# Kernel tuning notes

Measured on AMD Instinct MI355X. Metric: run time of the kernel, lower is better.

Reference implementation:

```python
import math
import jax, jax.numpy as jnp
from jax import lax
import numpy as np

D_MODEL = 2048
BATCH = 4
SEQ = 4096
DEPTH = 4

MIX_WIDTH = D_MODEL // 2
N_BRANCH = 4
Q_BLOCK = 128
DA_QK_DIM = 64
DA_V_DIM = 2 * DA_QK_DIM
DA_HEADS = MIX_WIDTH // DA_V_DIM
HG_DK = 128
HG_DV = 128
HG_HEADS = MIX_WIDTH // HG_DK
HG_CHUNK = 64
RW_HEAD = 64
RW_HEADS = MIX_WIDTH // RW_HEAD
RW_W_RANK = 64
RW_A_RANK = 64
RW_V_RANK = 32
RW_LN_EPS = 64e-5
SB_DIM = 128
SB_HEADS = MIX_WIDTH // SB_DIM
REL_BUCKETS = 32
REL_MAX_DIST = 128
LN_EPS = 1e-5
RMS_EPS = 1e-6
DEEPNORM_ALPHA = (2 * DEPTH) ** 0.25
DEEPNORM_BETA = (8 * DEPTH) ** -0.25

RW_MIX = 3 * MIX_WIDTH + RW_W_RANK + RW_A_RANK
COL_SIZES = (
    DA_HEADS * 2 * DA_QK_DIM, DA_HEADS * 2 * DA_QK_DIM, DA_HEADS * DA_V_DIM, MIX_WIDTH,
    HG_HEADS * HG_DK, HG_HEADS * HG_DK, HG_HEADS * HG_DV, MIX_WIDTH,
    RW_MIX, MIX_WIDTH,
    SB_HEADS * SB_DIM, SB_HEADS * SB_DIM, SB_HEADS * SB_DIM, MIX_WIDTH,
    N_BRANCH * D_MODEL,
)
IN_COLS = sum(COL_SIZES)
SPLIT_POINTS = tuple(int(c) for c in np.cumsum(COL_SIZES)[:-1])
RW_SPLITS = (MIX_WIDTH, 2 * MIX_WIDTH, 3 * MIX_WIDTH, 3 * MIX_WIDTH + RW_W_RANK)
MERGE_SPLITS = tuple(D_MODEL * i for i in range(1, N_BRANCH))


def layer_norm(x, g, b, eps=LN_EPS):
    xf = x.astype(jnp.float32)
    mu = jnp.mean(xf, -1, keepdims=True)
    var = jnp.mean(jnp.square(xf - mu), -1, keepdims=True)
    return ((xf - mu) * lax.rsqrt(var + eps) * g + b).astype(x.dtype)


def rms_norm(x, g, eps=RMS_EPS):
    xf = x.astype(jnp.float32)
    return (xf * lax.rsqrt(jnp.mean(xf * xf, -1, keepdims=True) + eps) * g).astype(x.dtype)


def token_shift(z):
    return jnp.pad(z[:, :-1], ((0, 0), (1, 0), (0, 0)))


def t5_bucket(dist):
    max_exact = REL_BUCKETS // 2
    n = jnp.maximum(dist, 0)
    nf = jnp.maximum(n, 1).astype(jnp.float32)
    large = max_exact + (jnp.log(nf / max_exact) / math.log(REL_MAX_DIST / max_exact)
                         * (REL_BUCKETS - max_exact)).astype(jnp.int32)
    large = jnp.minimum(large, REL_BUCKETS - 1)
    return jnp.where(n < max_exact, n, large)


def diff_attention(q, k, v, rel_table, lam, subln_g, layer):
    B, S, H, _, Dk = q.shape
    Dv = v.shape[-1]
    lam_init = 0.8 - 0.6 * math.exp(-0.3 * layer)
    lamf = lam.astype(jnp.float32)
    lam_full = jnp.exp(jnp.sum(lamf[0] * lamf[1])) - jnp.exp(jnp.sum(lamf[2] * lamf[3])) + lam_init
    nb = S // Q_BLOCK
    qb = q.reshape(B, nb, Q_BLOCK, H, 2, Dk).transpose(1, 0, 2, 3, 4, 5)
    kpos = jnp.arange(S)
    scale = Dk ** -0.5

    def block(args):
        qi, bi = args
        qpos = bi * Q_BLOCK + jnp.arange(Q_BLOCK)
        dist = qpos[:, None] - kpos[None, :]
        bias = rel_table[t5_bucket(dist)].astype(jnp.float32).transpose(2, 0, 1)
        s = jnp.einsum('bqhmd,bkhmd->bhmqk', qi, k).astype(jnp.float32) * scale + bias[None, :, None]
        s = jnp.where((dist >= 0)[None, None, None], s, -jnp.inf)
        p = jax.nn.softmax(s, axis=-1)
        a = p[:, :, 0] - lam_full * p[:, :, 1]
        return jnp.einsum('bhqk,bkhd->bqhd', a.astype(v.dtype), v)

    o = lax.map(block, (qb, jnp.arange(nb)))
    o = o.transpose(1, 0, 2, 3, 4).reshape(B, S, H, Dv)
    o = rms_norm(o, subln_g) * (1.0 - lam_init)
    return o.reshape(B, S, H * Dv)


def hgrn2_chunked(q, log_f, k, i):
    B, S, H, Dk = q.shape
    Dv = i.shape[-1]
    nc = S // HG_CHUNK
    f32 = jnp.float32

    def to_chunks(t):
        return t.astype(f32).reshape(B, nc, HG_CHUNK, H, t.shape[-1]).transpose(1, 0, 3, 2, 4)

    causal = jnp.tril(jnp.ones((HG_CHUNK, HG_CHUNK), dtype=bool))[:, :, None]

    def step(state, xs):
        qc, lfc, kc, ic = xs
        b = jnp.cumsum(lfc, axis=2)
        inter = jnp.einsum('bhcd,bhde->bhce', qc * jnp.exp(b), state)
        diff = b[:, :, :, None, :] - b[:, :, None, :, :]
        decay = jnp.exp(jnp.where(causal, diff, -jnp.inf))
        scores = jnp.sum(qc[:, :, :, None, :] * decay * kc[:, :, None, :, :], axis=-1)
        intra = jnp.einsum('bhts,bhse->bhte', scores, ic)
        b_last = b[:, :, -1:, :]
        state = (jnp.exp(b_last[:, :, 0, :])[..., None] * state
                 + jnp.einsum('bhsd,bhse->bhde', kc * jnp.exp(b_last - b), ic))
        return state, inter + intra

    state0 = jnp.zeros((B, H, Dk, Dv), f32)
    _, o = lax.scan(step, state0, (to_chunks(q), to_chunks(log_f), to_chunks(k), to_chunks(i)))
    return o.transpose(1, 0, 3, 2, 4).reshape(B, S, H, Dv)


def rwkv7_scan(r, w, k, v, a, b):
    B, S, H, N = r.shape

    def step(state, xs):
        rt, wt, kt, vt, at, bt = xs
        sa = jnp.einsum('bhvk,bhk->bhv', state, at)
        state = state * wt[:, :, None, :] + sa[..., None] * bt[:, :, None, :] + vt[..., None] * kt[:, :, None, :]
        return state, jnp.einsum('bhvk,bhk->bhv', state, rt)

    xs = tuple(t.transpose(1, 0, 2, 3) for t in (r, w, k, v, a, b))
    _, o = lax.scan(step, jnp.zeros((B, H, N, N), jnp.float32), xs)
    return o.transpose(1, 0, 2, 3)


def rwkv7_branch(zm, zg, v_gate_logit, v_first, mu, w0, w2, a0, a2, k_k, k_a, r_k, lnx_g, lnx_b):
    B, S, _ = zm.shape
    dt = zm.dtype
    f32 = jnp.float32
    zm = (zm + (token_shift(zm) - zm) * mu).astype(f32)
    r, k, v, wd, ad = jnp.split(zm, RW_SPLITS, axis=-1)
    w_log = -jax.nn.softplus(-(w0 + jnp.tanh(wd) @ w2)) - 0.5
    decay = jnp.exp(-jnp.exp(w_log))
    a = jax.nn.sigmoid(a0 + ad @ a2)
    if v_first is None:
        v_first = v
    else:
        v = v + (v_first - v) * jax.nn.sigmoid(v_gate_logit.astype(f32))

    def hd(t):
        return t.reshape(B, S, RW_HEADS, RW_HEAD)

    kk = hd(k * k_k)
    kk = kk / jnp.maximum(jnp.sqrt(jnp.sum(kk * kk, -1, keepdims=True)), 1e-12)
    k = k * (1.0 + (a - 1.0) * k_a)
    rh, kh, vh, ah = hd(r), hd(k), hd(v), hd(a)
    o = rwkv7_scan(rh, hd(decay), kh, vh, -kk, kk * ah)
    mu_o = jnp.mean(o, -1, keepdims=True)
    var_o = jnp.mean(jnp.square(o - mu_o), -1, keepdims=True)
    g_h = lnx_g.reshape(RW_HEADS, RW_HEAD)
    b_h = lnx_b.reshape(RW_HEADS, RW_HEAD)
    o = (o - mu_o) * lax.rsqrt(var_o + RW_LN_EPS) * g_h + b_h
    o = o + jnp.sum(rh * kh * r_k, -1, keepdims=True) * vh
    y = o.reshape(B, S, MIX_WIDTH).astype(dt) * jax.nn.silu(zg)
    return y, v_first


def stick_breaking_attention(q, k, v):
    B, S, H, D = q.shape
    nb = S // Q_BLOCK
    qb = q.reshape(B, nb, Q_BLOCK, H, D).transpose(1, 0, 2, 3, 4)
    kpos = jnp.arange(S)
    scale = D ** -0.5

    def block(args):
        qi, bi = args
        qpos = bi * Q_BLOCK + jnp.arange(Q_BLOCK)
        strict = (qpos[:, None] > kpos[None, :])[None, None]
        z = jnp.einsum('bqhd,bkhd->bhqk', qi, k).astype(jnp.float32) * scale
        log_beta = jax.nn.log_sigmoid(z)
        log_keep = jnp.where(strict, jax.nn.log_sigmoid(-z), 0.0)
        between = lax.cumsum(log_keep, axis=3, reverse=True) - log_keep
        wgt = jnp.where(strict, jnp.exp(log_beta + between), 0.0)
        return jnp.einsum('bhqk,bkhd->bqhd', wgt.astype(v.dtype), v)

    o = lax.map(block, (qb, jnp.arange(nb)))
    return o.transpose(1, 0, 2, 3, 4).reshape(B, S, H * D)


def setup_inputs(seed: int = 0) -> dict:
    key = jax.random.key(seed)
    ks = jax.random.split(key, 32)
    nrm = jax.random.normal
    f32 = jnp.float32
    L1 = DEPTH - 1
    return {
        'x': nrm(ks[0], (BATCH, SEQ, D_MODEL), f32),
        'w_in': nrm(ks[1], (DEPTH, D_MODEL, IN_COLS), f32) * D_MODEL ** -0.5,
        'rel_bias': nrm(ks[2], (REL_BUCKETS, DA_HEADS), f32) * 0.5,
        'da_lambda': nrm(ks[3], (DEPTH, 4, DA_QK_DIM), f32) * 0.1,
        'da_subln': 1.0 + 0.02 * nrm(ks[4], (DEPTH, DA_V_DIM), f32),
        'hg_lower': nrm(ks[5], (DEPTH, HG_HEADS * HG_DK), f32) * 0.5,
        'hg_norm': 1.0 + 0.02 * nrm(ks[6], (DEPTH, HG_DV), f32),
        'rw_mu': jax.random.uniform(ks[7], (DEPTH, RW_MIX), f32),
        'rw_w0': jax.random.uniform(ks[8], (DEPTH, MIX_WIDTH), f32, -6.0, -1.0),
        'rw_w2': nrm(ks[9], (DEPTH, RW_W_RANK, MIX_WIDTH), f32) * 0.1 * RW_W_RANK ** -0.5,
        'rw_a0': nrm(ks[10], (DEPTH, MIX_WIDTH), f32) * 0.1,
        'rw_a2': nrm(ks[11], (DEPTH, RW_A_RANK, MIX_WIDTH), f32) * 0.5 * RW_A_RANK ** -0.5,
        'rw_v1': nrm(ks[12], (L1, D_MODEL, RW_V_RANK), f32) * D_MODEL ** -0.5,
        'rw_v_mu': jax.random.uniform(ks[13], (L1, RW_V_RANK), f32),
        'rw_v0': 1.0 + 0.1 * nrm(ks[14], (L1, MIX_WIDTH), f32),
        'rw_v2': nrm(ks[15], (L1, RW_V_RANK, MIX_WIDTH), f32) * 0.5 * RW_V_RANK ** -0.5,
        'rw_kk': 0.85 + 0.05 * nrm(ks[16], (DEPTH, MIX_WIDTH), f32),
        'rw_ka': 1.0 + 0.05 * nrm(ks[17], (DEPTH, MIX_WIDTH), f32),
        'rw_rk': nrm(ks[18], (DEPTH, RW_HEADS, RW_HEAD), f32) * 0.1,
        'rw_lnx_g': 1.0 + 0.02 * nrm(ks[19], (DEPTH, MIX_WIDTH), f32),
        'rw_lnx_b': 0.02 * nrm(ks[20], (DEPTH, MIX_WIDTH), f32),
        'w_branch': nrm(ks[21], (DEPTH, N_BRANCH, MIX_WIDTH, D_MODEL), f32) * MIX_WIDTH ** -0.5,
        'w_out': nrm(ks[22], (DEPTH, D_MODEL, D_MODEL), f32) * D_MODEL ** -0.5 * DEEPNORM_BETA,
        'ln_g': 1.0 + 0.02 * nrm(ks[23], (DEPTH, D_MODEL), f32),
        'ln_b': 0.02 * nrm(ks[24], (DEPTH, D_MODEL), f32),
    }


def reference(x, w_in, rel_bias, da_lambda, da_subln, hg_lower, hg_norm, rw_mu, rw_w0, rw_w2, rw_a0,
              rw_a2, rw_v1, rw_v_mu, rw_v0, rw_v2, rw_kk, rw_ka, rw_rk, rw_lnx_g, rw_lnx_b,
              w_branch, w_out, ln_g, ln_b):
    B, S, _ = x.shape
    f32 = jnp.float32
    lbs = jnp.cumsum(jax.nn.softmax(hg_lower.astype(f32), axis=0), axis=0)
    lbs = lbs - lbs[0:1]
    h = x
    v_first = None
    for l in range(DEPTH):
        z = h @ w_in[l]
        (a_q, a_k, a_v, a_g, h_q, h_f, h_i, h_g, r_mix, r_g,
         s_q, s_k, s_v, s_g, m_g) = jnp.split(z, SPLIT_POINTS, axis=-1)

        y_a = diff_attention(a_q.reshape(B, S, DA_HEADS, 2, DA_QK_DIM), a_k.reshape(B, S, DA_HEADS, 2, DA_QK_DIM),
                             a_v.reshape(B, S, DA_HEADS, DA_V_DIM), rel_bias, da_lambda[l], da_subln[l], l)
        y_a = y_a * jax.nn.silu(a_g)

        lb = lbs[l]
        zf = h_f.astype(f32)
# ... rest of the reference not shown
```

## Files before the change

kernel.hip:

```cpp
#ifdef EMU
#include "emu.h"
#else
#include <hip/hip_runtime.h>
#include <cstdio>
#include <cstdint>
#endif

#ifndef CFG_D_MODEL
#define CFG_D_MODEL 2048
#endif
#ifndef CFG_BATCH
#define CFG_BATCH 4
#endif
#ifndef CFG_SEQ
#define CFG_SEQ 4096
#endif
#ifndef CFG_DEPTH
#define CFG_DEPTH 4
#endif
constexpr int D = CFG_D_MODEL, NB = CFG_BATCH, S = CFG_SEQ, L = CFG_DEPTH, MIX = D / 2, M = NB * S;
constexpr int AH = MIX / 128, HH = MIX / 128, RH = MIX / 64, SH = MIX / 128;
constexpr int RW_MIX = 3 * MIX + 128;
constexpr int C_AQ = 0, C_AK = MIX, C_AV = 2 * MIX, C_AG = 3 * MIX, C_HQ = 4 * MIX, C_HF = 5 * MIX, C_HI = 6 * MIX, C_HG = 7 * MIX;
constexpr int C_RM = 8 * MIX, C_RG = C_RM + RW_MIX, C_SQ = C_RG + MIX, C_SK = C_SQ + MIX, C_SV = C_SK + MIX, C_SG = C_SV + MIX, C_MG = C_SG + MIX;
// ... 167 lines not shown
    unsigned voffA, voffB;
    { int R, C; stage_rc(tid * 16, R, C); const int Rb = Epi::PERM ? ((R & ~31) + perm32(R & 31)) : R;
      voffA = (unsigned)(R * LDA + C) * 2u; voffB = (unsigned)(Rb * LDB + C) * 2u; }
    const size_t qA = (size_t)64 * LDA * 2, qB = (size_t)64 * LDB * 2;
    const size_t kstep = (size_t)(BK * 2);
    const size_t hstepA = (size_t)HALF * LDA * 2, hstepB = (size_t)HALF * LDB * 2;
    const size_t tstepA = 2 * hstepA, tstepB = 2 * hstepB;
    const unsigned ldsw = (unsigned)wid * 1024u;
    const int aoff = lds_byte(wr * 64 + fr, fq * 8), boff = lds_byte(wc * 32 + fr, fq * 8);
#define PG8_SA(b, h) (((b) * 2 + (h)) * HTB)
#define PG8_SB(b, h) ((4 + (b) * 2 + (h)) * HTB)
#define PG8_STAGE_X(bufoff, gbase, voff, q) do { _Pragma("unroll") for (int _i = 0; _i < 2; ++_i) \
        __builtin_amdgcn_global_load_lds((const unsigned*)((const char*)(gbase) + (size_t)_i * (q) + (voff)), (PG8_LAS unsigned*)(lds + (bufoff) + ldsw + _i * 8192), 16, 0, 0); } while (0)
#define PG8_STAGE_A(bufoff, gbase) PG8_STAGE_X(bufoff, gbase, voffA, qA)
#define PG8_STAGE_B(bufoff, gbase) PG8_STAGE_X(bufoff, gbase, voffB, qB)
#define PG8_LDA(dst, b, h) do { _Pragma("unroll") for (int m = 0; m < 4; ++m) _Pragma("unroll") for (int k = 0; k < 2; ++k) dst[m][k] = *(const PG8_LAS bf16x8*)(lds + PG8_SA(b, h) + aoff + m * 2048 + k * 1024); } while (0)
#define PG8_LDB(dst, b, h) do { _Pragma("unroll") for (int n = 0; n < 2; ++n) _Pragma("unroll") for (int k = 0; k < 2; ++k) dst[n][k] = *(const PG8_LAS bf16x8*)(lds + PG8_SB(b, h) + boff + n * 2048 + k * 1024); } while (0)
#define PG8_MMA(ai, bj, At, Bt) do { __builtin_amdgcn_s_setprio(1); _Pragma("unroll") for (int m = 0; m < 4; ++m) _Pragma("unroll") for (int n = 0; n < 2; ++n) _Pragma("unroll") for (int k = 0; k < 2; ++k) \
        acc[ai][bj][m][n] = __builtin_amdgcn_mfma_f32_16x16x32_bf16(Bt[n][k], At[m][k], acc[ai][bj][m][n], 0, 0, 0); __builtin_amdgcn_s_setprio(0); } while (0)
#define PG8_WAIT_V(n) asm volatile("s_waitcnt vmcnt(" #n ")" ::: "memory")
#define PG8_WAIT_L(n) asm volatile("s_waitcnt lgkmcnt(" #n ")" ::: "memory")
#define PG8_BAR __builtin_amdgcn_s_barrier()
#define PG8_SCHED __builtin_amdgcn_sched_barrier(0)
    Unit cur, nxt; int ui = 0;
    if (!S.next(0, cur)) return;
    f32x4 acc[2][2][4][2];
#pragma unroll
    for (int a = 0; a < 2; ++a)
#pragma unroll
        for (int b = 0; b < 2; ++b)
#pragma unroll
            for (int m = 0; m < 4; ++m)
#pragma unroll
                for (int n = 0; n < 2; ++n) acc[a][b][m][n] = (f32x4){0.f, 0.f, 0.f, 0.f};
    bf16x8 At[4][2], B0[2][2], B1[2][2];
    const char* cA = (const char*)g.A + (size_t)cur.pm * tstepA + (size_t)cur.ka * 2; const char* cB = (const char*)g.Bt + (size_t)cur.pn * tstepB;
    S.a_ready(cur);
    if constexpr (SP2) {
        PG8_STAGE_B(PG8_SB(0, 0), cB); PG8_STAGE_B(PG8_SB(0, 1), cB + hstepB); PG8_STAGE_A(PG8_SA(0, 0), cA); PG8_STAGE_A(PG8_SA(0, 1), cA + hstepA);
        if (wr == 1) PG8_BAR;
        PG8_WAIT_V(2); PG8_BAR;
        PG8_STAGE_B(PG8_SB(1, 0), cB + kstep); PG8_STAGE_A(PG8_SA(1, 0), cA + kstep); PG8_STAGE_B(PG8_SB(1, 1), cB + hstepB + kstep);
        PG8_WAIT_V(6); PG8_BAR;
    } else {
        PG8_STAGE_B(PG8_SB(0, 0), cB); PG8_STAGE_A(PG8_SA(0, 0), cA); PG8_STAGE_B(PG8_SB(0, 1), cB + hstepB); PG8_STAGE_A(PG8_SA(0, 1), cA + hstepA);
        if (wr == 1) PG8_BAR;
        PG8_WAIT_V(4); PG8_BAR;
        PG8_STAGE_B(PG8_SB(1, 0), cB + kstep); PG8_STAGE_A(PG8_SA(1, 0), cA + kstep); PG8_STAGE_B(PG8_SB(1, 1), cB + hstepB + kstep);
        PG8_WAIT_V(6); PG8_BAR;
    }
    for (;;) {
        const bool has_next = S.next(ui + 1, nxt);
        const char* nA = has_next ? (const char*)g.A + (size_t)nxt.pm * tstepA + (size_t)nxt.ka * 2 : cA; const char* nB = has_next ? (const char*)g.Bt + (size_t)nxt.pn * tstepB : cB;
        for (int t = 0; t < nt; t += 2) {
            if constexpr (Epi::MIDK > 0) { if (t > 0 && (t % Epi::MIDK) == 0) E.mid(acc, cur, t / Epi::MIDK - 1, wr, wc, fr, fq); }
            const bool last = (t == nt - 2);
            const char* a1 = cA + (size_t)(t + 1) * kstep;
            const char* a2 = last ? nA : cA + (size_t)(t + 2) * kstep; const char* b2 = last ? nB : cB + (size_t)(t + 2) * kstep;
            const char* a3 = a2 + kstep; const char* b3 = b2 + kstep;
            if (last && has_next) S.a_ready(nxt);
            if constexpr (SP2) {
            PG8_LDB(B0, 0, 0); PG8_LDB(B1, 0, 1); PG8_SCHED; PG8_LDA(At, 0, 0); PG8_STAGE_A(PG8_SA(1, 1), a1 + hstepA);
            PG8_WAIT_V(8); PG8_WAIT_L(0); PG8_BAR; PG8_MMA(0, 0, At, B0); PG8_MMA(0, 1, At, B1); PG8_BAR; PG8_SCHED;
            PG8_LDA(At, 0, 1); PG8_STAGE_B(PG8_SB(0, 0), b2); PG8_STAGE_B(PG8_SB(0, 1), b2 + hstepB); PG8_STAGE_A(PG8_SA(0, 0), a2);
            PG8_WAIT_V(8); PG8_WAIT_L(0); PG8_BAR; PG8_MMA(1, 0, At, B0); PG8_MMA(1, 1, At, B1); PG8_BAR; PG8_SCHED;
            PG8_LDB(B0, 1, 0); PG8_LDB(B1, 1, 1); PG8_SCHED; PG8_LDA(At, 1, 0); PG8_STAGE_A(PG8_SA(0, 1), a2 + hstepA);
            PG8_WAIT_V(8); PG8_WAIT_L(0); PG8_BAR; PG8_MMA(0, 0, At, B0); PG8_MMA(0, 1, At, B1); PG8_BAR; PG8_SCHED;
            PG8_LDA(At, 1, 1); PG8_STAGE_B(PG8_SB(1, 0), b3); PG8_STAGE_B(PG8_SB(1, 1), b3 + hstepB); PG8_STAGE_A(PG8_SA(1, 0), a3);
            PG8_WAIT_V(8); PG8_WAIT_L(0); PG8_BAR; PG8_MMA(1, 0, At, B0); PG8_MMA(1, 1, At, B1); PG8_BAR; PG8_SCHED;
            } else {
            PG8_LDB(B0, 0, 0); PG8_SCHED; PG8_LDA(At, 0, 0); PG8_STAGE_A(PG8_SA(1, 1), a1 + hstepA);
            PG8_WAIT_L(8); PG8_BAR; PG8_WAIT_L(0); PG8_MMA(0, 0, At, B0); PG8_BAR; PG8_SCHED;
            PG8_LDB(B1, 0, 1); PG8_STAGE_B(PG8_SB(0, 0), b2);
            PG8_BAR; PG8_WAIT_L(0); PG8_MMA(0, 1, At, B1); PG8_BAR;
            PG8_LDA(At, 0, 1); PG8_STAGE_A(PG8_SA(0, 0), a2);
            PG8_BAR; PG8_WAIT_L(0); PG8_MMA(1, 0, At, B0); PG8_BAR; PG8_SCHED;
            PG8_STAGE_B(PG8_SB(0, 1), b2 + hstepB);
            PG8_WAIT_V(6); PG8_BAR; PG8_MMA(1, 1, At, B1); PG8_BAR;
            PG8_LDB(B0, 1, 0); PG8_SCHED; PG8_LDA(At, 1, 0); PG8_STAGE_A(PG8_SA(0, 1), a2 + hstepA);
            PG8_WAIT_L(8); PG8_BAR; PG8_WAIT_L(0); PG8_MMA(0, 0, At, B0); PG8_BAR; PG8_SCHED;
            PG8_LDB(B1, 1, 1); PG8_STAGE_B(PG8_SB(1, 0), b3);
            PG8_BAR; PG8_WAIT_L(0); PG8_MMA(0, 1, At, B1); PG8_BAR;
            PG8_LDA(At, 1, 1); PG8_STAGE_A(PG8_SA(1, 0), a3);
            PG8_BAR; PG8_WAIT_L(0); PG8_MMA(1, 0, At, B0); PG8_BAR; PG8_SCHED;
            PG8_STAGE_B(PG8_SB(1, 1), b3 + hstepB);
            PG8_WAIT_V(6); PG8_BAR; PG8_MMA(1, 1, At, B1); PG8_BAR;
            }
        }
        if constexpr (ALIGN_EPI) { if (wr == 0) PG8_BAR; }
        if constexpr (!Epi::AFTER_DRAIN) { E(acc, cur, wr, wc, fr, fq); S.done(cur); }
        if (!has_next) break;
#pragma unroll
        for (int a = 0; a < 2; ++a)
#pragma unroll
            for (int b = 0; b < 2; ++b)
#pragma unroll
                for (int m = 0; m < 4; ++m)
#pragma unroll
                    for (int n = 0; n < 2; ++n) acc[a][b][m][n] = (f32x4){0.f, 0.f, 0.f, 0.f};
        cur = nxt; cA = nA; cB = nB; ++ui;
        if constexpr (ALIGN_EPI) { if (wr == 1) PG8_BAR; }
    }
    PG8_WAIT_V(0);
    if constexpr (!ALIGN_EPI) { if (wr == 0) PG8_BAR; }
    PG8_BAR;
    if constexpr (Epi::AFTER_DRAIN) { E.fused(acc, cur, wr, wc, fr, fq, lds, wid, lane); S.done(cur); }
#undef PG8_SA
#undef PG8_SB
#undef PG8_STAGE_X
#undef PG8_STAGE_A
#undef PG8_STAGE_B
#undef PG8_LDA
#undef PG8_LDB
#undef PG8_MMA
#undef PG8_WAIT_V
#undef PG8_WAIT_L
#undef PG8_BAR
#undef PG8_SCHED
}
#endif
}
#ifdef EMU
#define EPI_COORDS()
#else
#define EPI_COORDS() { const int t_ = TID(); const int w_ = RFL(t_ >> 6), l_ = t_ & 63; wr = w_ >> 2; wc = w_ & 3; fr = l_ & 15; fq = l_ >> 4; }
#endif
struct EpiInproj {
    static constexpr bool PERM = true, AFTER_DRAIN = false; static constexpr int MIDK = 0;
    bf16_t* O; int ldc; bf16_t* RHO; int gate_pn0;
    DM void operator()(const f32x4 (&acc)[2][2][4][2], const pg8::Unit& u, int wr, int wc, int fr, int fq) const {
        const int row0 = u.pm * 256 + wr * 64 + fr;
        if (u.pn < gate_pn0) { const int col0 = u.pn * 256 + wc * 32 + 8 * fq;
#pragma unroll
            for (int ai = 0; ai < 2; ++ai)
#pragma unroll
                for (int m = 0; m < 4; ++m) { bf16_t* rowp = O + (size_t)(row0 + ai * 128 + m * 16) * ldc + col0;
#pragma unroll
                    for (int bj = 0; bj < 2; ++bj) { const f32x4 v0 = acc[ai][bj][m][0], v1 = acc[ai][bj][m][1];
                        u32x4 w; w.x = pk2(v0[0], v0[1]); w.y = pk2(v0[2], v0[3]); w.z = pk2(v1[0], v1[1]); w.w = pk2(v1[2], v1[3]);
                        *(u32x4*)(rowp + bj * 128) = w; } }
        } else {
            const int T = u.pn - gate_pn0, pnc = T >> 2, bjc = (T & 3) >> 1, wcc = 2 * (T & 1) + (wc >> 1), fqc = fq, nc = wc & 1;
            bf16_t* base = RHO + ((((size_t)u.pm * (D / 256) + pnc) * 4) * 8 + (wr * 4 + wcc)) * (size_t)(16 * 64 * 8) + bjc * 512 + (fqc * 16 + fr) * 8 + nc * 4;
            constexpr size_t SEG_STRIDE = (size_t)8 * 16 * 64 * 8;
#pragma unroll
            for (int ai = 0; ai < 2; ++ai)
#pragma unroll
                for (int m = 0; m < 4; ++m) { bf16_t* rp = base + (ai * 4 + m) * 1024; float r0[4], r1[4], r2[4], r3[4];
#pragma unroll
                    for (int e = 0; e < 4; ++e) { const float d0 = 1.f + fexp(-acc[ai][0][m][0][e]), d1 = 1.f + fexp(-acc[ai][0][m][1][e]), d2 = 1.f + fexp(-acc[ai][1][m][0][e]), d3 = 1.f + fexp(-acc[ai][1][m][1][e]);
                        const float i0 = frcp(d0), i1 = frcp(d1), i2 = frcp(d2), i3 = frcp(d3);
                        r0[e] = i0; r1[e] = i1; r2[e] = i2; r3[e] = i3; }
                    u32x2 w; w.x = pk2(r0[0], r0[1]); w.y = pk2(r0[2], r0[3]); *(u32x2*)(rp) = w; w.x = pk2(r1[0], r1[1]); w.y = pk2(r1[2], r1[3]); *(u32x2*)(rp + SEG_STRIDE) = w;
                    w.x = pk2(r2[0], r2[1]); w.y = pk2(r2[2], r2[3]); *(u32x2*)(rp + 2 * SEG_STRIDE) = w; w.x = pk2(r3[0], r3[1]); w.y = pk2(r3[2], r3[3]); *(u32x2*)(rp + 3 * SEG_STRIDE) = w; } }
    }
};
struct EpiGateP {
    static constexpr bool PERM = false, AFTER_DRAIN = false; static constexpr int MIDK = 0;
    bf16_t* O; int ldc; const bf16_t* SG;
    DM void operator()(const f32x4 (&acc)[2][2][4][2], const pg8::Unit& u, int wr, int wc, int fr, int fq) const {
        const int n = u.pn / (D / 256), pnc = u.pn % (D / 256);
        const u32x4* base = (const u32x4*)(SG + ((((size_t)u.pm * (D / 256) + pnc) * 4 + n) * 8 + (wr * 4 + wc)) * (size_t)(16 * 64 * 8)) + (fq * 16 + fr);
        const int row0 = u.pm * 256 + wr * 64 + fr, col0 = u.pn * 256 + wc * 32 + 4 * fq;
#pragma unroll
        for (int ai = 0; ai < 2; ++ai)
#pragma unroll
            for (int m = 0; m < 4; ++m) { bf16_t* rowp = O + (size_t)(row0 + ai * 128 + m * 16) * ldc + col0;
#pragma unroll
                for (int bj = 0; bj < 2; ++bj) { const u32x4 g = base[((ai * 4 + m) * 2 + bj) * 64]; const f32x4 v0 = acc[ai][bj][m][0], v1 = acc[ai][bj][m][1];
                    u32x2 w0, w1; w0.x = pk2(v0[0] * bflo(g.x), v0[1] * bfhi(g.x)); w0.y = pk2(v0[2] * bflo(g.y), v0[3] * bfhi(g.y)); w1.x = pk2(v1[0] * bflo(g.z), v1[1] * bfhi(g.z)); w1.y = pk2(v1[2] * bflo(g.w), v1[3] * bfhi(g.w));
                    *(u32x2*)(rowp + bj * 128) = w0; *(u32x2*)(rowp + bj * 128 + 16) = w1; } }
    }
};
struct EpiF32 {
    static constexpr bool PERM = false, AFTER_DRAIN = false; static constexpr int MIDK = 0;
    float* O; int ldc;
    DM void operator()(const f32x4 (&acc)[2][2][4][2], const pg8::Unit& u, int wr, int wc, int fr, int fq) const {
        const int row0 = u.pm * 256 + wr * 64 + fr, col0 = u.pn * 256 + wc * 32 + 4 * fq;
#pragma unroll
        for (int ai = 0; ai < 2; ++ai)
#pragma unroll
            for (int m = 0; m < 4; ++m) { float* rowp = O + (size_t)(row0 + ai * 128 + m * 16) * ldc + col0;
#pragma unroll
                for (int bj = 0; bj < 2; ++bj)
#pragma unroll
                    for (int n = 0; n < 2; ++n) *(f32x4*)(rowp + bj * 128 + n * 16) = acc[ai][bj][m][n]; }
    }
};

#ifdef EMU
template <class Epi> static void emu_gemm(const pg8::Gemm g, const Epi& E, int ka_div = 0, int ka_mul = 0) {
    if (g.M % 256 || g.N % 256) { printf("emu_gemm: M %d N %d not multiples of 256\n", g.M, g.N); exit(1); }
    std::vector<float> C((size_t)256 * 256);
    const int seglen = (Epi::MIDK > 0) ? Epi::MIDK * 64 : g.K, nseg = g.K / seglen;
    for (int pm = 0; pm < g.M / 256; ++pm) for (int pn = 0; pn < g.N / 256; ++pn) {
        pg8::Unit u{pm, pn, 0};
        std::fill(C.begin(), C.end(), 0.f);
        for (int sg = 0; sg < nseg; ++sg) {
            for (int i = 0; i < 256; ++i) for (int j = 0; j < 256; ++j) { float a = 0.f; const bf16_t* ar = g.A + (size_t)(pm * 256 + i) * g.lda + sg * seglen + (ka_div ? (pn / ka_div) * ka_mul : 0); const bf16_t* br = g.Bt + (size_t)(pn * 256 + j) * g.ldb + sg * seglen;
                for (int k = 0; k < seglen; ++k) a += bf2f(ar[k]) * bf2f(br[k]); C[(size_t)i * 256 + j] += a; }
            const bool fin = (sg == nseg - 1);
            for (int wid = 0; wid < 8; ++wid) for (int lane = 0; lane < 64; ++lane) { const int wr = wid >> 2, wc = wid & 3, fr = lane & 15, fq = lane >> 4;
                f32x4 acc[2][2][4][2];
                for (int ai = 0; ai < 2; ++ai) for (int bj = 0; bj < 2; ++bj) for (int m = 0; m < 4; ++m) for (int n = 0; n < 2; ++n) for (int e = 0; e < 4; ++e) {
                    const int r = 128 * ai + 64 * wr + 16 * m + fr; const int c = Epi::PERM ? (128 * bj + 32 * wc + 8 * fq + 4 * n + e) : (128 * bj + 32 * wc + 16 * n + 4 * fq + e);
                    acc[ai][bj][m][n][e] = C[(size_t)r * 256 + c]; }
                if (fin) E(acc, u, wr, wc, fr, fq);
                else { if constexpr (Epi::MIDK > 0) E.mid(acc, u, sg, wr, wc, fr, fq);
                    for (int ai = 0; ai < 2; ++ai) for (int bj = 0; bj < 2; ++bj) for (int m = 0; m < 4; ++m) for (int n = 0; n < 2; ++n) for (int e = 0; e < 4; ++e) {
                        const int r = 128 * ai + 64 * wr + 16 * m + fr; const int c = Epi::PERM ? (128 * bj + 32 * wc + 8 * fq + 4 * n + e) : (128 * bj + 32 * wc + 16 * n + 4 * fq + e);
                        C[(size_t)r * 256 + c] = acc[ai][bj][m][n][e]; } } }
        }
    }
}
#endif
DI int gate_row(int sc) { const int n = sc / D, j = sc % D, jl = j & 63; return CG0 + 256 * (j >> 6) + 128 * (n >> 1) + 32 * (jl >> 4) + 8 * ((jl >> 2) & 3) + 4 * (n & 1) + (jl & 3); }
template <bool GATE> DI void transpose_item(const float* W, int N, bf16_t* dst, size_t ld_dst, int row_off, int col_off, LAS float* scr, int kb, int nb, int lane) {
    const int k0 = 64 * kb, n0 = 32 * nb;
#pragma unroll 8
    for (int i = 0; i < 32; ++i) { const int kk = 2 * i + (lane >> 5); scr[kk * 33 + (lane & 31)] = W[(size_t)(k0 + kk) * N + n0 + (lane & 31)]; }
    WAVE_SYNC();
    const int c = lane & 7;
#pragma unroll
    for (int j = 0; j < 4; ++j) { const int n = (lane >> 3) + 8 * j; const LAS float* s = scr + (8 * c) * 33 + n;
        u32x4 o; o.x = pk2(s[0 * 33], s[1 * 33]); o.y = pk2(s[2 * 33], s[3 * 33]); o.z = pk2(s[4 * 33], s[5 * 33]); o.w = pk2(s[6 * 33], s[7 * 33]);
        const int drow = GATE ? gate_row(n0 + n - C_MG) : (row_off + n0 + n);
        *(u32x4*)(dst + (size_t)drow * ld_dst + col_off + k0 + 8 * c) = o; }
    WAVE_SYNC();
}
__device__ const unsigned char T5_THR[15] = {19, 21, 24, 27, 31, 35, 40, 46, 52, 59, 67, 77, 87, 99, 113};
DI int t5_bucket(int n) { if (n < 16) return n; int b = 16;
#pragma unroll
    for (int i = 0; i < 15; ++i) b += (n >= (int)T5_THR[i]) ? 1 : 0;
    return b; }

DI void phase_prologue(KP p, lptr lds) {
    const int tid = TID(), lane = tid & 63, wave = tid >> 6;
    const int gw = blockIdx.x * 8 + wave, NGW = gridDim.x * 8;
    const size_t gt = (size_t)blockIdx.x * 512 + tid, NGT = (size_t)gridDim.x * 512;
    LAS float* scr = (LAS float*)(lds + wave * 8704);
    bf16_t* WIN = (bf16_t*)(p->ws + WS_WIN); bf16_t* WBR = (bf16_t*)(p->ws + WS_WBR); bf16_t* WOUT = (bf16_t*)(p->ws + WS_WOUT);
    constexpr int NI_IN = (D / 64) * (IN_COLS / 32), NI_V1 = (D / 64) * 1, NI_BR = (MIX / 64) * (D / 32), NI_OUT = (D / 64) * (D / 32);
    constexpr int PER_L = NI_IN + NI_V1 + 4 * NI_BR + NI_OUT;
    for (int it = gw; it < L * PER_L; it += NGW) {
        const int l = it / PER_L; int r = it % PER_L;
        if (r < NI_IN) { const int nblk = IN_COLS / 32, nb = r % nblk; const float* src = p->in[I_WIN] + (size_t)l * D * IN_COLS; bf16_t* dstw = WIN + (size_t)l * NP * D;
            if (32 * nb >= C_MG) transpose_item<true>(src, IN_COLS, dstw, D, 0, 0, scr, r / nblk, nb, lane); else transpose_item<false>(src, IN_COLS, dstw, D, 0, 0, scr, r / nblk, nb, lane); continue; } r -= NI_IN;
        if (r < NI_V1) { if (l > 0) transpose_item<false>(p->in[I_V1] + (size_t)(l - 1) * D * 32, 32, WIN + (size_t)l * NP * D, D, C_VD, 0, scr, r, 0, lane); continue; } r -= NI_V1;
        if (r < 4 * NI_BR) { const int n = r / NI_BR, rr = r % NI_BR, nblk = D / 32;
            transpose_item<false>(p->in[I_WBR] + ((size_t)l * 4 + n) * MIX * D, D, WBR + (size_t)l * 4 * D * MIX, MIX, n * D, 0, scr, rr / nblk, rr % nblk, lane); continue; } r -= 4 * NI_BR;
        { const int nblk = D / 32; transpose_item<false>(p->in[I_WOUT] + (size_t)l * D * D, D, WOUT + (size_t)l * D * D, D, 0, 0, scr, r / nblk, r % nblk, lane); }
    }
    for (int l = 0; l < L; ++l) { const int r0 = (l == 0) ? C_VD : C_VD + 32; const size_t n8 = (size_t)(CG0 - r0) * D / 8; u32x4* dst = (u32x4*)(WIN + ((size_t)l * NP + r0) * D);
        for (size_t i = gt; i < n8; i += NGT) dst[i] = (u32x4){0u, 0u, 0u, 0u}; }
    { const f32x4* x4 = (const f32x4*)p->in[I_X]; u32x2* xn = (u32x2*)(p->ws + WS_XN);
      for (size_t i = gt; i < (size_t)M * D / 4; i += NGT) { const f32x4 v = x4[i]; u32x2 o; o.x = pk2(v[0], v[1]); o.y = pk2(v[2], v[3]); xn[i] = o; } }
    { bf16_t* W2T = (bf16_t*)(p->ws + SM_W2T); bf16_t* A2T = (bf16_t*)(p->ws + SM_A2T); bf16_t* V2T = (bf16_t*)(p->ws + SM_V2T);
      for (size_t i = gt; i < (size_t)L * MIX * 64; i += NGT) { const int j = (int)(i % 64); const int c = (int)((i / 64) % MIX); const int l = (int)(i / ((size_t)64 * MIX));
          W2T[i] = f2bf(p->in[I_W2][((size_t)l * 64 + j) * MIX + c]); A2T[i] = f2bf(p->in[I_A2][((size_t)l * 64 + j) * MIX + c]); }
      for (size_t i = gt; i < (size_t)L * MIX * 32; i += NGT) { const int j = (int)(i % 32); const int c = (int)((i / 32) % MIX); const int l = (int)(i / ((size_t)32 * MIX));
          V2T[i] = (l > 0) ? f2bf(p->in[I_V2][((size_t)(l - 1) * 32 + j) * MIX + c]) : (bf16_t)0; } }
    if (blockIdx.x == 0) {
        float* LAM = (float*)(p->ws + SM_LAM); float* LB = (float*)(p->ws + SM_LB); float* BT = (float*)(p->ws + SM_BT);
        if (tid < L) { const float* lm = p->in[I_LAM] + (size_t)tid * 256; float s1 = 0.f, s2 = 0.f;
            for (int i = 0; i < 64; ++i) { s1 += lm[i] * lm[64 + i]; s2 += lm[128 + i] * lm[192 + i]; }
            const float li = 0.8f - 0.6f * expf(-0.3f * (float)tid); LAM[tid] = expf(s1) - expf(s2) + li; LAM[L + tid] = li; }
        for (int c = tid; c < MIX; c += 512) { float mx = -1e30f; for (int l = 0; l < L; ++l) mx = fmaxf(mx, p->in[I_HGLOW][(size_t)l * MIX + c]);
            float den = 0.f; for (int l = 0; l < L; ++l) den += expf(p->in[I_HGLOW][(size_t)l * MIX + c] - mx);
            float cum = 0.f; for (int l = 0; l < L; ++l) { if (l > 0) cum += expf(p->in[I_HGLOW][(size_t)l * MIX + c] - mx) / den;
                LB[(size_t)l * MIX + c] = cum; LB[(size_t)(L + l) * MIX + c] = (l > 0) ? logf(cum) : -1e30f; LB[(size_t)(2 * L + l) * MIX + c] = log1pf(-cum); } }
        for (int i = tid; i < AH * 132; i += 512) { const int h = i / 132, d = i % 132; const int bk = (d >= 128) ? 31 : t5_bucket(d); BT[i] = p->in[I_REL][bk * AH + h] * LOG2E; }
    }
}
constexpr int ATT_KSTR = 272, ATT_VSTR = 320;
constexpr int ATT_K_OFF = 0, ATT_V_OFF = 64 * ATT_KSTR, ATT_BUF = ATT_V_OFF + 64 * ATT_VSTR, ATT_BT_OFF = 2 * ATT_BUF, ATT_X_OFF = 0;
struct KVRegs { u32x4 k[2], v[2]; };
DI void load_kv(KVRegs& rg, const bf16_t* Z, size_t row0, int kcol, int vcol, int tid) {
#pragma unroll
    for (int i = 0; i < 2; ++i) { const int pc = tid + 512 * i, row = pc >> 4, c16 = pc & 15;
        rg.k[i] = *(const u32x4*)(Z + (row0 + row) * ZLD + kcol + c16 * 8);
        rg.v[i] = *(const u32x4*)(Z + (row0 + row) * ZLD + vcol + c16 * 8); }
}
DI void store_kv(const KVRegs& rg, lptr lds, int tid) {
#pragma unroll
    for (int i = 0; i < 2; ++i) { const int pc = tid + 512 * i, row = pc >> 4, c16 = pc & 15;
        *(LAS u32x4*)(lds + ATT_K_OFF + row * ATT_KSTR + c16 * 16) = rg.k[i];
        *(LAS u32x4*)(lds + ATT_V_OFF + row * ATT_VSTR + c16 * 16) = rg.v[i]; }
}
DI void pv_acc(f32x16 (&o)[4], const f32x16& pt, lptr lds, int kh, int lane) {
    const int hh = lane >> 5, gsub = (lane >> 4) & 1, i16 = lane & 15, qq = i16 >> 2, pp = i16 & 3;
#pragma unroll
    for (int s = 0; s < 2; ++s) {
        const bf16x8 pb = pack8(pt[8 * s], pt[8 * s + 1], pt[8 * s + 2], pt[8 * s + 3], pt[8 * s + 4], pt[8 * s + 5], pt[8 * s + 6], pt[8 * s + 7]);
        const lptr vrow = lds + ATT_V_OFF + (32 * kh + 16 * s + 4 * hh + qq) * ATT_VSTR + gsub * 32 + pp * 8;
#pragma unroll
        for (int db = 0; db < 4; ++db) {
            const s16x4 lo = TR_READ(vrow + db * 64), hi = TR_READ(vrow + 8 * ATT_VSTR + db * 64);
            o[db] = MFMA32(cat4(lo, hi), pb, o[db]); }
    }
}
DI void phase_att_a(KP p, int layer, lptr lds, int unit) {
    const int tid = TID(), lane = tid & 63, wid = RFL(tid >> 6), r = lane & 31, hh = lane >> 5;
    constexpr int NQB = S / 128;
// ... 701 lines not shown
}

#ifndef DBG_PHMASK
#define DBG_PHMASK 0xffff
#endif
struct BranchOrder {
    pg8::StaticOrder so;
    DM bool next(int i, pg8::Unit& u) const { if (!so.next(i, u)) return false; u.ka = (u.pn / (D / 256)) * MIX; return true; }
    DM void a_ready(const pg8::Unit&) const {}
    DM void done(const pg8::Unit&) const {}
};
#ifndef PROBE_REP
#define PROBE_REP 0
#endif
#ifndef PROBE_PREPSEL
#define PROBE_PREPSEL 7
#endif
#ifndef PROBE_MIXREP
#define PROBE_MIXREP 15
#endif
#ifndef DBG_MIXMASK
#define DBG_MIXMASK 15
#endif
DI void run_phase(KP p, int rep, int l, int ph, lptr lds) {
    unsigned char* ws = p->ws;
    if (!((DBG_PHMASK >> ph) & 1)) return;
    if (ph == PH_INPROJ) {
        pg8::Gemm g{(const bf16_t*)(ws + WS_XN), (const bf16_t*)(ws + WS_WIN) + (size_t)l * NP * D, M, NP, D, D, D};
        EpiInproj E{(bf16_t*)(ws + WS_Z), ZLD, (bf16_t*)(ws + WS_RHO), CG0 / 256};
#ifndef EMU
        pg8::StaticOrder so; so.init(M, NP, gridDim.x, blockIdx.x);
        pg8::gemm_phase<EpiInproj, pg8::StaticOrder, true, true, D, D, D>((LAS unsigned char*)lds, g, so, E);
#endif
        { const int first = (M / 256) * (NP / 256) % (int)gridDim.x;
          for (int s = ((int)blockIdx.x - first + (int)gridDim.x) % (int)gridDim.x; s < FX_NSTRIP; s += gridDim.x) phase_fx_project(p, l, lds, s); }
    } else if (ph == PH_RWPREP) {
        const int psel = rep ? PROBE_PREPSEL : 7;
        if (psel & 1) phase_rw_local(p, l, lds);
        if (psel & 2) phase_fx_fix(p, l);
        if (psel & 4) for (int u = blockIdx.x; u < U_HGC; u += gridDim.x) phase_hg_local(p, l, lds, u);
    } else if (ph == PH_RWLOC) {
    } else if (ph == PH_MIX) {
        unsigned* head = (unsigned*)(ws + WS_CTL) + CW_WQ + 64 * l + (rep ? 32 * 64 : 0);
        for (;;) { int u = next_unit(head, lds); if (u >= U_MIX) break;
            const int mm = rep ? PROBE_MIXREP : DBG_MIXMASK;
            if (u < U_SCAN) { if (mm & 1) phase_rw_scan(p, lds, u); continue; } u -= U_SCAN;
            if (u < U_HG) { if (mm & 2) phase_hg_scan(p, u); continue; } u -= U_HG;
            if (u < U_AA) { if (mm & 4) phase_att_a(p, l, lds, u); continue; } u -= U_AA;
            if (mm & 8) phase_att_d(p, l, lds, u); }
    } else if (ph == PH_RWPOST) {
        phase_rw_post(p, l);
        for (int u = blockIdx.x; u < U_HGC; u += gridDim.x) phase_hg_out(p, l, lds, u);
    } else if (ph == PH_BRANCH) {
        pg8::Gemm g{(const bf16_t*)(ws + WS_Y), (const bf16_t*)(ws + WS_WBR) + (size_t)l * 4 * D * MIX, M, 4 * D, MIX, 4 * MIX, MIX};
        EpiGateP E{(bf16_t*)(ws + WS_P), 4 * D, (const bf16_t*)(ws + WS_RHO)};
#ifndef EMU
        BranchOrder bo; bo.so.init(M, 4 * D, gridDim.x, blockIdx.x);
        pg8::gemm_phase<EpiGateP, BranchOrder, true, true, 4 * MIX, MIX, MIX>((LAS unsigned char*)lds, g, bo, E);
#endif
    } else if (ph == PH_SUM) {
        const size_t gt = (size_t)blockIdx.x * 512 + TID(), NGT = (size_t)gridDim.x * 512; const u32x4* P4 = (const u32x4*)(ws + WS_P); u32x4* MG4 = (u32x4*)(ws + WS_MG);
        for (size_t i = gt; i < (size_t)M * D / 8; i += NGT) { const size_t m = i / (D / 8), c = i % (D / 8); const u32x4* src = P4 + m * (4 * D / 8) + c;
            const u32x4 a0 = src[0], a1 = src[D / 8], a2 = src[2 * (D / 8)], a3 = src[3 * (D / 8)]; u32x4 o;
            o.x = pk2((bflo(a0.x) + bflo(a1.x)) + (bflo(a2.x) + bflo(a3.x)), (bfhi(a0.x) + bfhi(a1.x)) + (bfhi(a2.x) + bfhi(a3.x))); o.y = pk2((bflo(a0.y) + bflo(a1.y)) + (bflo(a2.y) + bflo(a3.y)), (bfhi(a0.y) + bfhi(a1.y)) + (bfhi(a2.y) + bfhi(a3.y)));
            o.z = pk2((bflo(a0.z) + bflo(a1.z)) + (bflo(a2.z) + bflo(a3.z)), (bfhi(a0.z) + bfhi(a1.z)) + (bfhi(a2.z) + bfhi(a3.z))); o.w = pk2((bflo(a0.w) + bflo(a1.w)) + (bflo(a2.w) + bflo(a3.w)), (bfhi(a0.w) + bfhi(a1.w)) + (bfhi(a2.w) + bfhi(a3.w)));
            MG4[i] = o; }
    } else if (ph == PH_OUT) {
        pg8::Gemm g{(const bf16_t*)(ws + WS_MG), (const bf16_t*)(ws + WS_WOUT) + (size_t)l * D * D, M, D, D, D, D};
        EpiF32 E{(float*)(ws + WS_OUTF), D};
#ifndef EMU
        pg8::StaticOrder so; so.init(M, D, gridDim.x, blockIdx.x);
        pg8::gemm_phase<EpiF32, pg8::StaticOrder, true, true, D, D, D>((LAS unsigned char*)lds, g, so, E);
#endif
    } else if (ph == PH_LN) {
        phase_ln(p, l);
    }
}

#ifndef EMU
__global__ void __launch_bounds__(NWAVES * 64, 2) fwd(Args a) {
    extern __shared__ __attribute__((aligned(16))) unsigned char lds_raw[];
    lptr lds = (lptr)lds_raw;
    volatile LAS unsigned* MISC = (volatile LAS unsigned*)(lds + MISC_OFF);
    for (int u = threadIdx.x; u < (LDS_BYTES - LDS_RING) / 4; u += NWAVES * 64) ((LAS unsigned*)(lds + LDS_RING))[u] = 0u;
    __syncthreads();
    typedef const __attribute__((address_space(4))) Args* KA;
    KA ka = (KA)__builtin_amdgcn_kernarg_segment_ptr();
    const int mega = ka->mega, do_pro = ka->do_pro, l_lo = ka->l_lo, l_hi = ka->l_hi, ph_lo = ka->ph_lo, ph_hi = ka->ph_hi;
    auto kp = [&]() -> KP { KA k2 = ka; asm volatile("" : "+s"(k2)); return &k2->p; };
    XcdBarrier bar; bar.bar = (unsigned*)(ka->p.ws + WS_CTL) + CW_BAR; bar.x = 0; bar.st = nullptr;
    if (mega) bar = xcd_barrier_post((unsigned*)(ka->p.ws + WS_CTL) + CW_BAR, MISC + 8);
#define SEAM() do { if (mega) xcd_barrier(bar); } while (0)
    if (do_pro != 0 && ((DBG_PHMASK >> 8) & 1) != 0) { phase_prologue(kp(), lds); SEAM(); }
    for (int l = l_lo; l < l_hi; ++l) {
        if (ph_lo <= PH_INPROJ && PH_INPROJ < ph_hi) { run_phase(kp(), 0, l, PH_INPROJ, lds); SEAM(); if ((PROBE_REP >> PH_INPROJ) & 1) { run_phase(kp(), 1, l, PH_INPROJ, lds); SEAM(); } }
        if (ph_lo <= PH_RWPREP && PH_RWPREP < ph_hi) { run_phase(kp(), 0, l, PH_RWPREP, lds); SEAM(); if ((PROBE_REP >> PH_RWPREP) & 1) { run_phase(kp(), 1, l, PH_RWPREP, lds); SEAM(); } }
        if (ph_lo <= PH_MIX && PH_MIX < ph_hi) { run_phase(kp(), 0, l, PH_MIX, lds); SEAM(); if ((PROBE_REP >> PH_MIX) & 1) { run_phase(kp(), 1, l, PH_MIX, lds); SEAM(); } }
        if (ph_lo <= PH_RWPOST && PH_RWPOST < ph_hi) { run_phase(kp(), 0, l, PH_RWPOST, lds); SEAM(); if ((PROBE_REP >> PH_RWPOST) & 1) { run_phase(kp(), 1, l, PH_RWPOST, lds); SEAM(); } }
        if (ph_lo <= PH_BRANCH && PH_BRANCH < ph_hi) { run_phase(kp(), 0, l, PH_BRANCH, lds); SEAM(); if ((PROBE_REP >> PH_BRANCH) & 1) { run_phase(kp(), 1, l, PH_BRANCH, lds); SEAM(); } }
        if (ph_lo <= PH_SUM && PH_SUM < ph_hi) { run_phase(kp(), 0, l, PH_SUM, lds); SEAM(); if ((PROBE_REP >> PH_SUM) & 1) { run_phase(kp(), 1, l, PH_SUM, lds); SEAM(); } }
        if (ph_lo <= PH_OUT && PH_OUT < ph_hi) { run_phase(kp(), 0, l, PH_OUT, lds); SEAM(); if ((PROBE_REP >> PH_OUT) & 1) { run_phase(kp(), 1, l, PH_OUT, lds); SEAM(); } }
        if (ph_lo <= PH_LN && PH_LN < ph_hi) { run_phase(kp(), 0, l, PH_LN, lds); SEAM(); }
    }
#undef SEAM
}

#ifndef MK_MEGA
#define MK_MEGA 1
#endif
extern "C" void kernel_launch(void* const* d_in, const int* in_sizes, int n_in, void* d_out, int out_size, void* d_ws, size_t ws_size, hipStream_t stream) {
    static int grid = 0;
    if (grid == 0) {
        if (n_in != 25 || in_sizes[0] != M * D || out_size != M * D || ws_size < WS_END) { fprintf(stderr, "kernel_launch: shape/workspace mismatch (n_in %d, in0 %d, out %d, ws %zu need %zu)\n", n_in, n_in > 0 ? in_sizes[0] : -1, out_size, ws_size, (size_t)WS_END); grid = -1; return; }
        int dev = 0, cus = 0, per_cu = 0;
        if (hipGetDevice(&dev) != hipSuccess || hipDeviceGetAttribute(&cus, hipDeviceAttributeMultiprocessorCount, dev) != hipSuccess) { grid = -1; return; }
        if (hipFuncSetAttribute((const void*)fwd, hipFuncAttributeMaxDynamicSharedMemorySize, LDS_BYTES) != hipSuccess) { fprintf(stderr, "kernel_launch: hipFuncSetAttribute failed\n"); grid = -1; return; }
        if (hipOccupancyMaxActiveBlocksPerMultiprocessor(&per_cu, (const void*)fwd, NWAVES * 64, LDS_BYTES) != hipSuccess || per_cu < 1) fprintf(stderr, "kernel_launch: occupancy query says %d\n", per_cu);
        (void)hipGetLastError();
        grid = cus;
    }
    if (grid < 0) return;
    (void)hipMemsetAsync((char*)d_ws + WS_CTL, 0, CTL_BYTES, stream);
    Args a{};
    for (int i = 0; i < 25; ++i) a.p.in[i] = (const float*)d_in[i];
    a.p.out = (float*)d_out; a.p.ws = (unsigned char*)d_ws;
    if (MK_MEGA) {
        a.do_pro = 1; a.l_lo = 0; a.l_hi = L; a.ph_lo = 0; a.ph_hi = PH_COUNT; a.mega = 1;
        hipLaunchKernelGGL(fwd, dim3(grid), dim3(NWAVES * 64), LDS_BYTES, stream, a);
    } else {
        a.mega = 0; a.do_pro = 1; a.l_lo = 0; a.l_hi = 0; a.ph_lo = 0; a.ph_hi = 0;
        hipLaunchKernelGGL(fwd, dim3(grid), dim3(NWAVES * 64), LDS_BYTES, stream, a);
        a.do_pro = 0;
        for (int l = 0; l < L; ++l) for (int ph = 0; ph < PH_COUNT; ++ph) { a.l_lo = l; a.l_hi = l + 1; a.ph_lo = ph; a.ph_hi = ph + 1;
            hipLaunchKernelGGL(fwd, dim3(grid), dim3(NWAVES * 64), LDS_BYTES, stream, a); }
    }
}
#endif
```

Before: 13.84 ms.

## Fuse branch projections into one K-concatenated GEMM with ratio-scaled gates

The four per-branch up-projections, each written to a 4*D-wide buffer and then summed in a separate PH_SUM pass, become a single GEMM with K=4*MIX over a concatenated weight layout. The accumulator is rescaled at each branch boundary by ratios of successive sigmoid gates (sigma_n/sigma_{n+1}), so only the last gate is applied at the end. The intent is to remove the write and re-read of the 4*D partials and one grid-wide barrier per layer. In exchange, the gate-ratio trick can lose precision or blow up when gates are very small, and the K loop gains mid-loop epilogue calls.

```diff
diff --git a/kernel.hip b/kernel.hip
--- a/kernel.hip
+++ b/kernel.hip
@@ -243,8 +243,7 @@
     for (;;) {
         const bool has_next = S.next(ui + 1, nxt);
         const char* nA = has_next ? (const char*)g.A + (size_t)nxt.pm * tstepA + (size_t)nxt.ka * 2 : cA; const char* nB = has_next ? (const char*)g.Bt + (size_t)nxt.pn * tstepB : cB;
-        for (int t = 0; t < nt; t += 2) {
-            if constexpr (Epi::MIDK > 0) { if (t > 0 && (t % Epi::MIDK) == 0) E.mid(acc, cur, t / Epi::MIDK - 1, wr, wc, fr, fq); }
+        auto kbody = [&](const int t) __attribute__((always_inline)) {
             const bool last = (t == nt - 2);
             const char* a1 = cA + (size_t)(t + 1) * kstep;
             const char* a2 = last ? nA : cA + (size_t)(t + 2) * kstep; const char* b2 = last ? nB : cB + (size_t)(t + 2) * kstep;
@@ -277,6 +276,14 @@
             PG8_STAGE_B(PG8_SB(1, 1), b3 + hstepB);
             PG8_WAIT_V(6); PG8_BAR; PG8_MMA(1, 1, At, B1); PG8_BAR;
             }
+        };
+        if constexpr (Epi::MIDK > 0) {
+#pragma unroll 1
+            for (int t0 = 0; t0 < nt; t0 += Epi::MIDK) { if (t0 > 0) E.mid(acc, cur, t0 / Epi::MIDK - 1, wr, wc, fr, fq);
+#pragma unroll 1
+                for (int t = t0; t < t0 + Epi::MIDK; t += 2) kbody(t); }
+        } else {
+            for (int t = 0; t < nt; t += 2) kbody(t);
         }
         if constexpr (ALIGN_EPI) { if (wr == 0) PG8_BAR; }
         if constexpr (!Epi::AFTER_DRAIN) { E(acc, cur, wr, wc, fr, fq); S.done(cur); }
@@ -341,7 +348,7 @@
 #pragma unroll
                     for (int e = 0; e < 4; ++e) { const float d0 = 1.f + fexp(-acc[ai][0][m][0][e]), d1 = 1.f + fexp(-acc[ai][0][m][1][e]), d2 = 1.f + fexp(-acc[ai][1][m][0][e]), d3 = 1.f + fexp(-acc[ai][1][m][1][e]);
                         const float i0 = frcp(d0), i1 = frcp(d1), i2 = frcp(d2), i3 = frcp(d3);
-                        r0[e] = i0; r1[e] = i1; r2[e] = i2; r3[e] = i3; }
+                        r0[e] = d1 * i0; r1[e] = d2 * i1; r2[e] = d3 * i2; r3[e] = i3; }
                     u32x2 w; w.x = pk2(r0[0], r0[1]); w.y = pk2(r0[2], r0[3]); *(u32x2*)(rp) = w; w.x = pk2(r1[0], r1[1]); w.y = pk2(r1[2], r1[3]); *(u32x2*)(rp + SEG_STRIDE) = w;
                     w.x = pk2(r2[0], r2[1]); w.y = pk2(r2[2], r2[3]); *(u32x2*)(rp + 2 * SEG_STRIDE) = w; w.x = pk2(r3[0], r3[1]); w.y = pk2(r3[2], r3[3]); *(u32x2*)(rp + 3 * SEG_STRIDE) = w; } }
     }
@@ -352,6 +359,35 @@
     DM void operator()(const f32x4 (&acc)[2][2][4][2], const pg8::Unit& u, int wr, int wc, int fr, int fq) const {
         const int n = u.pn / (D / 256), pnc = u.pn % (D / 256);
         const u32x4* base = (const u32x4*)(SG + ((((size_t)u.pm * (D / 256) + pnc) * 4 + n) * 8 + (wr * 4 + wc)) * (size_t)(16 * 64 * 8)) + (fq * 16 + fr);
+        const int row0 = u.pm * 256 + wr * 64 + fr, col0 = u.pn * 256 + wc * 32 + 4 * fq;
+#pragma unroll
+        for (int ai = 0; ai < 2; ++ai)
+#pragma unroll
+            for (int m = 0; m < 4; ++m) { bf16_t* rowp = O + (size_t)(row0 + ai * 128 + m * 16) * ldc + col0;
+#pragma unroll
+                for (int bj = 0; bj < 2; ++bj) { const u32x4 g = base[((ai * 4 + m) * 2 + bj) * 64]; const f32x4 v0 = acc[ai][bj][m][0], v1 = acc[ai][bj][m][1];
+                    u32x2 w0, w1; w0.x = pk2(v0[0] * bflo(g.x), v0[1] * bfhi(g.x)); w0.y = pk2(v0[2] * bflo(g.y), v0[3] * bfhi(g.y)); w1.x = pk2(v1[0] * bflo(g.z), v1[1] * bfhi(g.z)); w1.y = pk2(v1[2] * bflo(g.w), v1[3] * bfhi(g.w));
+                    *(u32x2*)(rowp + bj * 128) = w0; *(u32x2*)(rowp + bj * 128 + 16) = w1; } }
+    }
+};
+struct EpiMerged {
+    static constexpr bool PERM = false, AFTER_DRAIN = false; static constexpr int MIDK = MIX / 64;
+    bf16_t* O; int ldc; const bf16_t* RHO;
+    DM void mid(f32x4 (&acc)[2][2][4][2], const pg8::Unit& u, int seg, int wr, int wc, int fr, int fq) const {
+        EPI_COORDS();
+        const u32x4* base = (const u32x4*)(RHO + ((((size_t)u.pm * (D / 256) + u.pn) * 4 + seg) * 8 + (wr * 4 + wc)) * (size_t)(16 * 64 * 8)) + (fq * 16 + fr);
+#pragma unroll
+        for (int q = 0; q < 2; ++q) { u32x4 gv[8];
+#pragma unroll
+            for (int i = 0; i < 8; ++i) gv[i] = base[(q * 8 + i) * 64];
+#pragma unroll
+            for (int i = 0; i < 8; ++i) { const int idx = q * 8 + i, ai = idx >> 3, m = (idx >> 1) & 3, bj = idx & 1; const u32x4 g = gv[i];
+                acc[ai][bj][m][0] = acc[ai][bj][m][0] * (f32x4){bflo(g.x), bfhi(g.x), bflo(g.y), bfhi(g.y)}; acc[ai][bj][m][1] = acc[ai][bj][m][1] * (f32x4){bflo(g.z), bfhi(g.z), bflo(g.w), bfhi(g.w)}; }
+            SCHED_FENCE(); }
+    }
+    DM void operator()(const f32x4 (&acc)[2][2][4][2], const pg8::Unit& u, int wr, int wc, int fr, int fq) const {
+        EPI_COORDS();
+        const u32x4* base = (const u32x4*)(RHO + ((((size_t)u.pm * (D / 256) + u.pn) * 4 + 3) * 8 + (wr * 4 + wc)) * (size_t)(16 * 64 * 8)) + (fq * 16 + fr);
         const int row0 = u.pm * 256 + wr * 64 + fr, col0 = u.pn * 256 + wc * 32 + 4 * fq;
 #pragma unroll
         for (int ai = 0; ai < 2; ++ai)
@@ -439,7 +475,7 @@
             if (32 * nb >= C_MG) transpose_item<true>(src, IN_COLS, dstw, D, 0, 0, scr, r / nblk, nb, lane); else transpose_item<false>(src, IN_COLS, dstw, D, 0, 0, scr, r / nblk, nb, lane); continue; } r -= NI_IN;
         if (r < NI_V1) { if (l > 0) transpose_item<false>(p->in[I_V1] + (size_t)(l - 1) * D * 32, 32, WIN + (size_t)l * NP * D, D, C_VD, 0, scr, r, 0, lane); continue; } r -= NI_V1;
         if (r < 4 * NI_BR) { const int n = r / NI_BR, rr = r % NI_BR, nblk = D / 32;
-            transpose_item<false>(p->in[I_WBR] + ((size_t)l * 4 + n) * MIX * D, D, WBR + (size_t)l * 4 * D * MIX, MIX, n * D, 0, scr, rr / nblk, rr % nblk, lane); continue; } r -= 4 * NI_BR;
+            transpose_item<false>(p->in[I_WBR] + ((size_t)l * 4 + n) * MIX * D, D, WBR + (size_t)l * D * 4 * MIX, 4 * MIX, 0, n * MIX, scr, rr / nblk, rr % nblk, lane); continue; } r -= 4 * NI_BR;
         { const int nblk = D / 32; transpose_item<false>(p->in[I_WOUT] + (size_t)l * D * D, D, WOUT + (size_t)l * D * D, D, 0, 0, scr, r / nblk, r % nblk, lane); }
     }
     for (int l = 0; l < L; ++l) { const int r0 = (l == 0) ? C_VD : C_VD + 32; const size_t n8 = (size_t)(CG0 - r0) * D / 8; u32x4* dst = (u32x4*)(WIN + ((size_t)l * NP + r0) * D);
@@ -1247,19 +1283,13 @@
         phase_rw_post(p, l);
         for (int u = blockIdx.x; u < U_HGC; u += gridDim.x) phase_hg_out(p, l, lds, u);
     } else if (ph == PH_BRANCH) {
-        pg8::Gemm g{(const bf16_t*)(ws + WS_Y), (const bf16_t*)(ws + WS_WBR) + (size_t)l * 4 * D * MIX, M, 4 * D, MIX, 4 * MIX, MIX};
-        EpiGateP E{(bf16_t*)(ws + WS_P), 4 * D, (const bf16_t*)(ws + WS_RHO)};
+        pg8::Gemm g{(const bf16_t*)(ws + WS_Y), (const bf16_t*)(ws + WS_WBR) + (size_t)l * D * 4 * MIX, M, D, 4 * MIX, 4 * MIX, 4 * MIX};
+        EpiMerged E{(bf16_t*)(ws + WS_MG), D, (const bf16_t*)(ws + WS_RHO)};
 #ifndef EMU
-        BranchOrder bo; bo.so.init(M, 4 * D, gridDim.x, blockIdx.x);
-        pg8::gemm_phase<EpiGateP, BranchOrder, true, true, 4 * MIX, MIX, MIX>((LAS unsigned char*)lds, g, bo, E);
+        pg8::StaticOrder so; so.init(M, D, gridDim.x, blockIdx.x);
+        pg8::gemm_phase<EpiMerged, pg8::StaticOrder, true, true, 4 * MIX, 4 * MIX, 4 * MIX>((LAS unsigned char*)lds, g, so, E);
 #endif
     } else if (ph == PH_SUM) {
-        const size_t gt = (size_t)blockIdx.x * 512 + TID(), NGT = (size_t)gridDim.x * 512; const u32x4* P4 = (const u32x4*)(ws + WS_P); u32x4* MG4 = (u32x4*)(ws + WS_MG);
-        for (size_t i = gt; i < (size_t)M * D / 8; i += NGT) { const size_t m = i / (D / 8), c = i % (D / 8); const u32x4* src = P4 + m * (4 * D / 8) + c;
-            const u32x4 a0 = src[0], a1 = src[D / 8], a2 = src[2 * (D / 8)], a3 = src[3 * (D / 8)]; u32x4 o;
-            o.x = pk2((bflo(a0.x) + bflo(a1.x)) + (bflo(a2.x) + bflo(a3.x)), (bfhi(a0.x) + bfhi(a1.x)) + (bfhi(a2.x) + bfhi(a3.x))); o.y = pk2((bflo(a0.y) + bflo(a1.y)) + (bflo(a2.y) + bflo(a3.y)), (bfhi(a0.y) + bfhi(a1.y)) + (bfhi(a2.y) + bfhi(a3.y)));
-            o.z = pk2((bflo(a0.z) + bflo(a1.z)) + (bflo(a2.z) + bflo(a3.z)), (bfhi(a0.z) + bfhi(a1.z)) + (bfhi(a2.z) + bfhi(a3.z))); o.w = pk2((bflo(a0.w) + bflo(a1.w)) + (bflo(a2.w) + bflo(a3.w)), (bfhi(a0.w) + bfhi(a1.w)) + (bfhi(a2.w) + bfhi(a3.w)));
-            MG4[i] = o; }
     } else if (ph == PH_OUT) {
         pg8::Gemm g{(const bf16_t*)(ws + WS_MG), (const bf16_t*)(ws + WS_WOUT) + (size_t)l * D * D, M, D, D, D, D};
         EpiF32 E{(float*)(ws + WS_OUTF), D};
@@ -1293,7 +1323,6 @@
         if (ph_lo <= PH_MIX && PH_MIX < ph_hi) { run_phase(kp(), 0, l, PH_MIX, lds); SEAM(); if ((PROBE_REP >> PH_MIX) & 1) { run_phase(kp(), 1, l, PH_MIX, lds); SEAM(); } }
         if (ph_lo <= PH_RWPOST && PH_RWPOST < ph_hi) { run_phase(kp(), 0, l, PH_RWPOST, lds); SEAM(); if ((PROBE_REP >> PH_RWPOST) & 1) { run_phase(kp(), 1, l, PH_RWPOST, lds); SEAM(); } }
         if (ph_lo <= PH_BRANCH && PH_BRANCH < ph_hi) { run_phase(kp(), 0, l, PH_BRANCH, lds); SEAM(); if ((PROBE_REP >> PH_BRANCH) & 1) { run_phase(kp(), 1, l, PH_BRANCH, lds); SEAM(); } }
-        if (ph_lo <= PH_SUM && PH_SUM < ph_hi) { run_phase(kp(), 0, l, PH_SUM, lds); SEAM(); if ((PROBE_REP >> PH_SUM) & 1) { run_phase(kp(), 1, l, PH_SUM, lds); SEAM(); } }
         if (ph_lo <= PH_OUT && PH_OUT < ph_hi) { run_phase(kp(), 0, l, PH_OUT, lds); SEAM(); if ((PROBE_REP >> PH_OUT) & 1) { run_phase(kp(), 1, l, PH_OUT, lds); SEAM(); } }
         if (ph_lo <= PH_LN && PH_LN < ph_hi) { run_phase(kp(), 0, l, PH_LN, lds); SEAM(); }
     }
```

Result: faster. 13.17 ms (-4.8%).
